# Optimization experiments

Measured on AMD Instinct MI355X. Metric: run time of the kernel, lower is better.

## Reference

```python
"""Hybrid chunk-causal streaming-encoder block (1 layer) with parallel gated token mixers.

Inputs:
  x : (BATCH, SEQ, D_MODEL) float32 residual stream
  p : (DEPTH, BATCH, SEQ, 256) float32 per-layer input embeddings
  plus per-layer parameters stacked along a leading DEPTH axis and a final norm gain.
Output: (BATCH, SEQ, D_MODEL) float32.

Per layer:
  h = RMSNorm(x)
  one combined input projection h @ w_in -> [diff q | diff k | diff v | MLA c_q | MLA c_kv | MLA k_rope | gate A | gate B]
  branch A: differential attention (partial rotary on first quarter of head dims, theta 5e5)
  branch B: multi-head latent attention (low-rank q and kv, decoupled shared rotary key)
  each branch projected to D_MODEL, merged by per-channel sigmoid gates, one output projection, residual add
  SwiGLU FFN (pre-RMSNorm), residual add
  per-layer embedding: (p[i] @ w_ple) * sigmoid(RMSNorm(x) @ w_ple_gate + b), residual add
Final RMSNorm.
All attention is chunk-causal: key chunk index <= query chunk index (CHUNK = 64).
"""
import math
import jax, jax.numpy as jnp
from jax import lax
import numpy as np

D_MODEL = 1024
BATCH = 16
SEQ = 2048
DEPTH = 1

CHUNK = 64
Q_BLOCK = 128
NORM_EPS = 1e-6
NEG_INF = -1e30

DIFF_HEAD_DIM = 64
DIFF_HEADS = D_MODEL // (2 * DIFF_HEAD_DIM)
DIFF_V_DIM = 2 * DIFF_HEAD_DIM
DIFF_ROT_DIM = DIFF_HEAD_DIM // 4
ROPE_THETA = 500000.0

MLA_HEADS = 8
MLA_NOPE_DIM = 64
MLA_ROPE_DIM = 32
MLA_V_DIM = 64
MLA_Q_LORA = 3 * D_MODEL // 8
MLA_KV_LORA = D_MODEL // 4
MLA_ROPE_THETA = 10000.0

FFN_HIDDEN = ((8 * D_MODEL + 3 * 256 - 1) // (3 * 256)) * 256

PLE_DIM = 256

IN_SPLITS = (
    2 * DIFF_HEADS * DIFF_HEAD_DIM,
    2 * DIFF_HEADS * DIFF_HEAD_DIM,
    DIFF_HEADS * DIFF_V_DIM,
    MLA_Q_LORA,
    MLA_KV_LORA,
    MLA_ROPE_DIM,
    D_MODEL,
    D_MODEL,
)
IN_COLS = sum(IN_SPLITS)
IN_SPLIT_POINTS = [int(c) for c in np.cumsum(IN_SPLITS)[:-1]]


def rmsnorm(x, g):
    xf = x.astype(jnp.float32)
    y = xf * lax.rsqrt(jnp.mean(xf * xf, axis=-1, keepdims=True) + NORM_EPS)
    return (y * g.astype(jnp.float32)).astype(x.dtype)


def apply_rope(x, rot_dim, theta):
    """Rotary (rotate-half) on the first rot_dim channels of x: (B, S, H, d)."""
    seq = x.shape[1]
    half = rot_dim // 2
    pos = jnp.arange(seq, dtype=jnp.float32)
    inv_freq = theta ** (-(jnp.arange(0, rot_dim, 2, dtype=jnp.float32) / rot_dim))
    ang = pos[:, None] * inv_freq[None, :]
    cos = jnp.cos(ang)[None, :, None, :]
    sin = jnp.sin(ang)[None, :, None, :]
    xr = x[..., :rot_dim].astype(jnp.float32)
    x1, x2 = xr[..., :half], xr[..., half:]
    rot = jnp.concatenate([x1 * cos - x2 * sin, x2 * cos + x1 * sin], axis=-1).astype(x.dtype)
    return jnp.concatenate([rot, x[..., rot_dim:]], axis=-1)


def chunk_mask(q_start, seq):
    """(Q_BLOCK, seq) boolean: key chunk <= query chunk."""
    q_chunk = (q_start + jnp.arange(Q_BLOCK)) // CHUNK
    k_chunk = jnp.arange(seq) // CHUNK
    return k_chunk[None, :] <= q_chunk[:, None]


def masked_softmax(scores, mask):
    s = jnp.where(mask, scores.astype(jnp.float32), NEG_INF)
    return jax.nn.softmax(s, axis=-1)


def blocks_to_seq(o):
    """(NB, B, H, Q_BLOCK, d) -> (B, S, H, d)."""
    nb, b, h, qb, d = o.shape
    return jnp.transpose(o, (1, 0, 3, 2, 4)).reshape(b, nb * qb, h, d)


def diff_attention(q1, q2, k1, k2, v, lam):
    """q*, k*: (B, H, S, d); v: (B, H, S, 2d); lam: scalar. Returns (B, S, H, 2d)."""
    seq = q1.shape[2]
    scale = DIFF_HEAD_DIM ** -0.5

    def block(i):
        s0 = i * Q_BLOCK
        mask = chunk_mask(s0, seq)
        qb1 = lax.dynamic_slice_in_dim(q1, s0, Q_BLOCK, axis=2)
        qb2 = lax.dynamic_slice_in_dim(q2, s0, Q_BLOCK, axis=2)
        a1 = masked_softmax(jnp.einsum('bhqd,bhkd->bhqk', qb1, k1).astype(jnp.float32) * scale, mask)
        a2 = masked_softmax(jnp.einsum('bhqd,bhkd->bhqk', qb2, k2).astype(jnp.float32) * scale, mask)
        w = (a1 - lam * a2).astype(v.dtype)
        return jnp.einsum('bhqk,bhkd->bhqd', w, v)

    return blocks_to_seq(lax.map(block, jnp.arange(seq // Q_BLOCK)))


def mla_attention(q_nope, q_rope, k_nope, k_rope, v):
    """q_nope,k_nope: (B,H,S,dn); q_rope: (B,H,S,dr); k_rope: (B,S,dr) shared; v: (B,H,S,dv)."""
    seq = q_nope.shape[2]
    scale = (MLA_NOPE_DIM + MLA_ROPE_DIM) ** -0.5

    def block(i):
        s0 = i * Q_BLOCK
        mask = chunk_mask(s0, seq)
        qn = lax.dynamic_slice_in_dim(q_nope, s0, Q_BLOCK, axis=2)
        qr = lax.dynamic_slice_in_dim(q_rope, s0, Q_BLOCK, axis=2)
        s = (jnp.einsum('bhqd,bhkd->bhqk', qn, k_nope).astype(jnp.float32)
             + jnp.einsum('bhqr,bkr->bhqk', qr, k_rope).astype(jnp.float32)) * scale
        a = masked_softmax(s, mask).astype(v.dtype)
        return jnp.einsum('bhqk,bhkd->bhqd', a, v)

    return blocks_to_seq(lax.map(block, jnp.arange(seq // Q_BLOCK)))


def setup_inputs(seed: int = 0) -> dict:
    key = jax.random.key(seed)
    ks = jax.random.split(key, 32)
    f32 = jnp.float32

    def nrm(k, shape, scale):
        return jax.random.normal(k, shape, f32) * scale

    def gain(k, shape):
        return 1.0 + 0.05 * jax.random.normal(k, shape, f32)

    L, D = DEPTH, D_MODEL
    return {
        "x": nrm(ks[0], (BATCH, SEQ, D), 1.0),
        "p": nrm(ks[1], (DEPTH, BATCH, SEQ, PLE_DIM), 1.0),
        "attn_norm": gain(ks[2], (L, D)),
        "w_in": nrm(ks[3], (L, D, IN_COLS), D ** -0.5),
        "b_gate": nrm(ks[4], (L, 2, D), 0.1),
        "lam_q1": nrm(ks[5], (L, DIFF_HEAD_DIM), 0.1),
        "lam_k1": nrm(ks[6], (L, DIFF_HEAD_DIM), 0.1),
        "lam_q2": nrm(ks[7], (L, DIFF_HEAD_DIM), 0.1),
        "lam_k2": nrm(ks[8], (L, DIFF_HEAD_DIM), 0.1),
        "diff_subln": gain(ks[9], (L, DIFF_V_DIM)),
        "w_o_diff": nrm(ks[10], (L, DIFF_HEADS * DIFF_V_DIM, D), (DIFF_HEADS * DIFF_V_DIM) ** -0.5),
        "q_norm": gain(ks[11], (L, MLA_Q_LORA)),
        "w_uq": nrm(ks[12], (L, MLA_Q_LORA, MLA_HEADS * (MLA_NOPE_DIM + MLA_ROPE_DIM)), MLA_Q_LORA ** -0.5),
        "kv_norm": gain(ks[13], (L, MLA_KV_LORA)),
        "w_ukv": nrm(ks[14], (L, MLA_KV_LORA, MLA_HEADS * (MLA_NOPE_DIM + MLA_V_DIM)), MLA_KV_LORA ** -0.5),
        "w_o_mla": nrm(ks[15], (L, MLA_HEADS * MLA_V_DIM, D), (MLA_HEADS * MLA_V_DIM) ** -0.5),
        "w_out": nrm(ks[16], (L, D, D), D ** -0.5),
        "ffn_norm": gain(ks[17], (L, D)),
        "w_ffn_gate": nrm(ks[18], (L, D, FFN_HIDDEN), D ** -0.5),
        "w_ffn_up": nrm(ks[19], (L, D, FFN_HIDDEN), D ** -0.5),
        "w_ffn_down": nrm(ks[20], (L, FFN_HIDDEN, D), FFN_HIDDEN ** -0.5),
        "ple_norm": gain(ks[21], (L, D)),
        "w_ple_gate": nrm(ks[22], (L, D, D), D ** -0.5),
        "b_ple_gate": nrm(ks[23], (L, D), 0.1),
        "w_ple": nrm(ks[24], (L, PLE_DIM, D), PLE_DIM ** -0.5),
        "final_norm": gain(ks[25], (D,)),
    }


def reference(x, p, attn_norm, w_in, b_gate, lam_q1, lam_k1, lam_q2, lam_k2, diff_subln,
              w_o_diff, q_norm, w_uq, kv_norm, w_ukv, w_o_mla, w_out, ffn_norm,
              w_ffn_gate, w_ffn_up, w_ffn_down, ple_norm, w_ple_gate, b_ple_gate, w_ple,
              final_norm):
    B, S, _ = x.shape
    for i in range(DEPTH):
        h = rmsnorm(x, attn_norm[i])
        proj = jnp.einsum('bsd,dc->bsc', h, w_in[i])
        dq, dk, dv, cq, ckv, kr, ga, gb = jnp.split(proj, IN_SPLIT_POINTS, axis=-1)

        dq = apply_rope(dq.reshape(B, S, 2 * DIFF_HEADS, DIFF_HEAD_DIM), DIFF_ROT_DIM, ROPE_THETA)
        dk = apply_rope(dk.reshape(B, S, 2 * DIFF_HEADS, DIFF_HEAD_DIM), DIFF_ROT_DIM, ROPE_THETA)
        dq = jnp.transpose(dq.reshape(B, S, DIFF_HEADS, 2, DIFF_HEAD_DIM), (3, 0, 2, 1, 4))
        dk = jnp.transpose(dk.reshape(B, S, DIFF_HEADS, 2, DIFF_HEAD_DIM), (3, 0, 2, 1, 4))
        dv = jnp.transpose(dv.reshape(B, S, DIFF_HEADS, DIFF_V_DIM), (0, 2, 1, 3))
        lam_init = 0.8 - 0.6 * math.exp(-0.3 * i)
        lam = (jnp.exp(jnp.sum(lam_q1[i].astype(jnp.float32) * lam_k1[i].astype(jnp.float32)))
               - jnp.exp(jnp.sum(lam_q2[i].astype(jnp.float32) * lam_k2[i].astype(jnp.float32)))
               + lam_init)
        od = diff_attention(dq[0], dq[1], dk[0], dk[1], dv, lam)
        od = rmsnorm(od, diff_subln[i]) * (1.0 - lam_init)
        out_a = jnp.einsum('bsc,cd->bsd', od.reshape(B, S, DIFF_HEADS * DIFF_V_DIM), w_o_diff[i])

        q = jnp.einsum('bsr,rc->bsc', rmsnorm(cq, q_norm[i]), w_uq[i])
        q = q.reshape(B, S, MLA_HEADS, MLA_NOPE_DIM + MLA_ROPE_DIM)
        q_nope = jnp.transpose(q[..., :MLA_NOPE_DIM], (0, 2, 1, 3))
        q_rope = jnp.transpose(apply_rope(q[..., MLA_NOPE_DIM:], MLA_ROPE_DIM, MLA_ROPE_THETA), (0, 2, 1, 3))
        kv = jnp.einsum('bsr,rc->bsc', rmsnorm(ckv, kv_norm[i]), w_ukv[i])
        kv = kv.reshape(B, S, MLA_HEADS, MLA_NOPE_DIM + MLA_V_DIM)
        k_nope = jnp.transpose(kv[..., :MLA_NOPE_DIM], (0, 2, 1, 3))
        v_mla = jnp.transpose(kv[..., MLA_NOPE_DIM:], (0, 2, 1, 3))
        k_rope = apply_rope(kr[:, :, None, :], MLA_ROPE_DIM, MLA_ROPE_THETA)[:, :, 0, :]
        om = mla_attention(q_nope, q_rope, k_nope, k_rope, v_mla)
        out_b = jnp.einsum('bsc,cd->bsd', om.reshape(B, S, MLA_HEADS * MLA_V_DIM), w_o_mla[i])

        merged = jax.nn.sigmoid(ga + b_gate[i, 0]) * out_a + jax.nn.sigmoid(gb + b_gate[i, 1]) * out_b
        x = x + jnp.einsum('bsd,de->bse', merged, w_out[i])

        h = rmsnorm(x, ffn_norm[i])
        hid = jax.nn.silu(jnp.einsum('bsd,df->bsf', h, w_ffn_gate[i])) * jnp.einsum('bsd,df->bsf', h, w_ffn_up[i])
        x = x + jnp.einsum('bsf,fd->bsd', hid, w_ffn_down[i])

        h = rmsnorm(x, ple_norm[i])
        gate = jax.nn.sigmoid(jnp.einsum('bsd,de->bse', h, w_ple_gate[i]) + b_ple_gate[i])
        x = x + jnp.einsum('bsp,pd->bsd', p[i], w_ple[i]) * gate

    return rmsnorm(x, final_norm)
```

## Files before the change

kernel.hip:

```cpp
#include <hip/hip_runtime.h>
#include <hip/hip_cooperative_groups.h>
#include <cstdio>
#include <cstdint>
namespace cg = cooperative_groups;

constexpr int M_TOK = 32768, SEQ_LEN = 2048;
constexpr float NEPS = 1e-6f;
constexpr float LOG2E_F = 1.4426950408889634f;
constexpr float QS_D = 0.125f * LOG2E_F;
constexpr float QS_M = 0.10206207261596575f * LOG2E_F;
namespace pg8 {
#define PG8_LAS __attribute__((address_space(3)))
typedef unsigned short bf16_t;
typedef short bf16x8 __attribute__((ext_vector_type(8)));
typedef float f32x4 __attribute__((ext_vector_type(4)));
typedef unsigned u32x4 __attribute__((ext_vector_type(4)));
constexpr int BM = 256, BK = 64, HALF = 128, HTB = HALF * BK * 2  , STAGE_BYTES = 8 * HTB, NXCD = 8, WGM = 8;

__host__ __device__ __forceinline__ int lds_byte(int r, int c) { const int st = (r >> 4) * 2 + (c >> 5), rr = r & 15, cc = c & 31, ob = rr * 64 + cc * 2; return st * 1024 + (ob ^ (((ob >> 9) & 1) << 5)); }
__host__ __device__ __forceinline__ void stage_rc(int b, int& R, int& C) { const int st = b / 1024, sb = b % 1024, swz = sb ^ (((sb >> 9) & 1) << 5); R = (st >> 1) * 16 + swz / 64; C = (st & 1) * 32 + (swz % 64) / 2; }
__host__ __device__ __forceinline__ int perm32(int rho) { const int n = rho >> 4, i = rho & 15; return 8 * (i >> 2) + 4 * n + (i & 3); }

struct Unit { int pm, pn; };
struct Gemm { const bf16_t* A; const bf16_t* Bt; int M, N, K; };
// ... 296 lines not shown
            const char* a2 = last ? nA : cA + (size_t)(t + 2) * kstep; const char* b2 = last ? nB : cB + (size_t)(t + 2) * kstep;
            const char* a3 = a2 + kstep; const char* b3 = b2 + kstep;
            if (last && has_next) S.a_ready(nxt);
            if constexpr (SP2) {
            PG8_LDB(B0, 0, 0); PG8_LDB(B1, 0, 1); PG8_SCHED; PG8_LDA(At, 0, 0); PG8_STAGE(PG8_SA(1, 1), a1 + hstep, voffA);
            PG8_WAIT_V(8); PG8_WAIT_L(0); PG8_BAR; PG8_MMA(0, 0, At, B0); PG8_MMA(0, 1, At, B1); PG8_BAR; PG8_SCHED;
            PG8_LDA(At, 0, 1); PG8_STAGE(PG8_SB(0, 0), b2, voffB); PG8_STAGE(PG8_SB(0, 1), b2 + hstep, voffB); PG8_STAGE(PG8_SA(0, 0), a2, voffA);
            PG8_WAIT_V(8); PG8_WAIT_L(0); PG8_BAR; PG8_MMA(1, 0, At, B0); PG8_MMA(1, 1, At, B1); PG8_BAR; PG8_SCHED;
            PG8_LDB(B0, 1, 0); PG8_LDB(B1, 1, 1); PG8_SCHED; PG8_LDA(At, 1, 0); PG8_STAGE(PG8_SA(0, 1), a2 + hstep, voffA);
            PG8_WAIT_V(8); PG8_WAIT_L(0); PG8_BAR; PG8_MMA(0, 0, At, B0); PG8_MMA(0, 1, At, B1); PG8_BAR; PG8_SCHED;
            PG8_LDA(At, 1, 1); PG8_STAGE(PG8_SB(1, 0), b3, voffB); PG8_STAGE(PG8_SB(1, 1), b3 + hstep, voffB); PG8_STAGE(PG8_SA(1, 0), a3, voffA);
            PG8_WAIT_V(8); PG8_WAIT_L(0); PG8_BAR; PG8_MMA(1, 0, At, B0); PG8_MMA(1, 1, At, B1); PG8_BAR; PG8_SCHED;
            } else {
            PG8_LDB(B0, 0, 0); PG8_SCHED; PG8_LDA(At, 0, 0); PG8_STAGE(PG8_SA(1, 1), a1 + hstep, voffA);
            PG8_WAIT_L(8); PG8_BAR; PG8_WAIT_L(0); PG8_MMA(0, 0, At, B0); PG8_BAR; PG8_SCHED;
            PG8_LDB(B1, 0, 1); PG8_STAGE(PG8_SB(0, 0), b2, voffB);
            PG8_BAR; PG8_WAIT_L(0); PG8_MMA(0, 1, At, B1); PG8_BAR;
            PG8_LDA(At, 0, 1); PG8_STAGE(PG8_SA(0, 0), a2, voffA);
            PG8_BAR; PG8_WAIT_L(0); PG8_MMA(1, 0, At, B0); PG8_BAR; PG8_SCHED;
            PG8_STAGE(PG8_SB(0, 1), b2 + hstep, voffB);
            PG8_WAIT_V(6); PG8_BAR; PG8_MMA(1, 1, At, B1); PG8_BAR;
            PG8_LDB(B0, 1, 0); PG8_SCHED; PG8_LDA(At, 1, 0); PG8_STAGE(PG8_SA(0, 1), a2 + hstep, voffA);
            PG8_WAIT_L(8); PG8_BAR; PG8_WAIT_L(0); PG8_MMA(0, 0, At, B0); PG8_BAR; PG8_SCHED;
            PG8_LDB(B1, 1, 1); PG8_STAGE(PG8_SB(1, 0), b3, voffB);
            PG8_BAR; PG8_WAIT_L(0); PG8_MMA(0, 1, At, B1); PG8_BAR;
            PG8_LDA(At, 1, 1); PG8_STAGE(PG8_SA(1, 0), a3, voffA);
            PG8_BAR; PG8_WAIT_L(0); PG8_MMA(1, 0, At, B0); PG8_BAR; PG8_SCHED;
            PG8_STAGE(PG8_SB(1, 1), b3 + hstep, voffB);
            PG8_WAIT_V(6); PG8_BAR; PG8_MMA(1, 1, At, B1); PG8_BAR;
            }
        }
        if constexpr (ALIGN_EPI) { if (wr == 0) PG8_BAR; }
        if constexpr (!Epi::AFTER_DRAIN) { E(acc, cur, wr, wc, fr, fq); S.done(cur); }
        if (!has_next) break;
#pragma unroll
        for (int a = 0; a < 2; ++a)
#pragma unroll
            for (int b = 0; b < 2; ++b)
#pragma unroll
                for (int m = 0; m < 4; ++m)
#pragma unroll
                    for (int n = 0; n < 2; ++n) acc[a][b][m][n] = (f32x4){0.f, 0.f, 0.f, 0.f};
        cur = nxt; cA = nA; cB = nB; ++ui;
        if constexpr (ALIGN_EPI) { if (wr == 1) PG8_BAR; }
    }
    PG8_WAIT_V(0);
    if constexpr (!ALIGN_EPI) { if (wr == 0) PG8_BAR; }
    PG8_BAR;
    if constexpr (Epi::AFTER_DRAIN) { E.fused(acc, cur, wr, wc, fr, fq, lds, wid, lane); S.done(cur); }
#undef PG8_SA
#undef PG8_SB
#undef PG8_STAGE
#undef PG8_LDA
#undef PG8_LDB
#undef PG8_MMA
#undef PG8_WAIT_V
#undef PG8_WAIT_L
#undef PG8_BAR
#undef PG8_SCHED
}
}
namespace att {
#define ATT_LAS __attribute__((address_space(3)))
typedef unsigned short bf16_t;
typedef short bf16x8 __attribute__((ext_vector_type(8)));
typedef short s16x4 __attribute__((ext_vector_type(4)));
typedef float f32x16 __attribute__((ext_vector_type(16)));
typedef float f32x4 __attribute__((ext_vector_type(4)));
typedef unsigned u32x4 __attribute__((ext_vector_type(4)));
typedef unsigned u32x2 __attribute__((ext_vector_type(2)));
constexpr int KB0 = 0, KBSZ = 12288, VB0 = 24576, VBSZ = 16384;
__device__ __forceinline__ float swap_max(float m) { auto rr = __builtin_amdgcn_permlane32_swap(__float_as_uint(m), __float_as_uint(m), false, false); return fmaxf(__uint_as_float(rr[0]), __uint_as_float(rr[1])); }
__device__ __forceinline__ float swap_sum(float m) { auto rr = __builtin_amdgcn_permlane32_swap(__float_as_uint(m), __float_as_uint(m), false, false); return __uint_as_float(rr[0]) + __uint_as_float(rr[1]); }
__device__ __forceinline__ s16x4 vtr(const ATT_LAS char* p) { return __builtin_bit_cast(s16x4, __builtin_amdgcn_ds_read_tr16_b64_v4i16((ATT_LAS s16x4*)p)); }
__device__ __forceinline__ float max3f(float a, float b, float c) { float r; asm("v_max3_f32 %0, %1, %2, %3" : "=v"(r) : "v"(a), "v"(b), "v"(c)); return r; }
__device__ __forceinline__ int crow(int r, int hi) { return (r & 3) + 8 * (r >> 2) + 4 * hi; }

template <int DQK, int DV, bool MLA>
__device__ __forceinline__ void attn_pass(ATT_LAS char* lds, const bf16_t* qp, const bf16_t* kg, const bf16_t* krg, const bf16_t* vg, int NT, int myNT, f32x16 (&o)[DV / 32], float& linv) {
    int tid_ = threadIdx.x; asm volatile("" : "+v"(tid_)); const int tid = tid_, lane = tid & 63, wid = __builtin_amdgcn_readfirstlane(tid >> 6), r32 = lane & 31, hi = lane >> 5;
    bf16x8 qr[DQK / 16];
#pragma unroll
    for (int d0 = 0; d0 < DQK / 16; ++d0) qr[d0] = *(const bf16x8*)(qp + d0 * 16);
    const bf16_t* ksrc = kg + (size_t)lane * 1024 + wid * 8;
    const bf16_t* krsrc = krg + (size_t)lane * 32 + (wid & 3) * 8;
    const bf16_t* vsrc = vg + (size_t)(16 * (wid & 3) + (lane >> 2)) * 1024 + (wid >> 2) * 32 + (lane & 3) * 8;
    const int sto = wid * 1024 + lane * 16;
    u32x4 kr0 = {0u, 0u, 0u, 0u}, kr1 = kr0, vr0 = kr0, vr1 = kr0;
#define ATT_LOAD(t) do { kr0 = *(const u32x4*)(ksrc + (size_t)(t) * 65536); if (MLA) { if (wid < 4) kr1 = *(const u32x4*)(krsrc + (size_t)(t) * 2048); } \
        vr0 = *(const u32x4*)(vsrc + (size_t)(t) * 65536); if (DV == 128) vr1 = *(const u32x4*)(vsrc + (size_t)(t) * 65536 + 64); } while (0)
#define ATT_STORE(b) do { *(ATT_LAS u32x4*)(lds + KB0 + (b) * KBSZ + sto) = kr0; if (MLA) { if (wid < 4) *(ATT_LAS u32x4*)(lds + KB0 + (b) * KBSZ + 8192 + sto) = kr1; } \
        *(ATT_LAS u32x4*)(lds + VB0 + (b) * VBSZ + sto) = vr0; if (DV == 128) *(ATT_LAS u32x4*)(lds + VB0 + (b) * VBSZ + 8192 + sto) = vr1; } while (0)
#pragma unroll
    for (int i = 0; i < DV / 32; ++i)
#pragma unroll
        for (int r = 0; r < 16; ++r) o[i][r] = 0.f;
    float mref = 0.f, lsum = 0.f;
    ATT_LOAD(0); ATT_STORE(0); __syncthreads();
    for (int t = 0; t < NT; ++t) {
        const int b = t & 1;
        if (t + 1 < NT) ATT_LOAD(t + 1);
        if (t < myNT) {
            const ATT_LAS char* kp = lds + KB0 + b * KBSZ + hi * 1024 + r32 * 16;
            f32x16 p0, p1;
#pragma unroll
            for (int r = 0; r < 16; ++r) { p0[r] = -mref; p1[r] = -mref; }
#pragma unroll
            for (int d0 = 0; d0 < DQK / 16; ++d0) {
                const bf16x8 k0 = *(const ATT_LAS bf16x8*)(kp + d0 * 2048), k1 = *(const ATT_LAS bf16x8*)(kp + d0 * 2048 + 512);
                p0 = __builtin_amdgcn_mfma_f32_32x32x16_bf16(k0, qr[d0], p0, 0, 0, 0);
                p1 = __builtin_amdgcn_mfma_f32_32x32x16_bf16(k1, qr[d0], p1, 0, 0, 0);
            }
            asm volatile("s_nop 15\n\ts_nop 7" : "+v"(p0), "+v"(p1));
            float mxa = max3f(p0[0], p0[1], p1[0]), mxb = max3f(p0[2], p0[3], p1[1]); mxa = max3f(mxa, p1[2], p1[3]);
#pragma unroll
            for (int r = 4; r < 16; r += 4) { mxa = max3f(mxa, p0[r], p0[r + 1]); mxb = max3f(mxb, p0[r + 2], p0[r + 3]); mxa = max3f(mxa, p1[r], p1[r + 1]); mxb = max3f(mxb, p1[r + 2], p1[r + 3]); }
            float mx = swap_max(max3f(mxa, mxb, mxb));
            if (__any(mx > 8.f)) {
                const float dl = fmaxf(mx, 0.f), al = __builtin_amdgcn_exp2f(-dl);
                lsum *= al;
#pragma unroll
                for (int i = 0; i < DV / 32; ++i)
#pragma unroll
                    for (int r = 0; r < 16; ++r) o[i][r] *= al;
#pragma unroll
                for (int r = 0; r < 16; ++r) { p0[r] -= dl; p1[r] -= dl; }
                mref += dl;
            }
            float ls = 0.f;
#pragma unroll
            for (int r = 0; r < 16; ++r) { p0[r] = __builtin_amdgcn_exp2f(p0[r]); p1[r] = __builtin_amdgcn_exp2f(p1[r]); ls += p0[r] + p1[r]; }
            lsum += ls;
            u32x4 pw[4];
#pragma unroll
            for (int j = 0; j < 4; ++j) { pw[0][j] = pg8::pk2(p0[2 * j], p0[2 * j + 1]); pw[1][j] = pg8::pk2(p0[8 + 2 * j], p0[9 + 2 * j]); pw[2][j] = pg8::pk2(p1[2 * j], p1[2 * j + 1]); pw[3][j] = pg8::pk2(p1[8 + 2 * j], p1[9 + 2 * j]); }
            const ATT_LAS char* vp = lds + VB0 + b * VBSZ + ((lane >> 4) & 1) * 32 + (lane & 3) * 8 + (4 * hi + ((lane & 15) >> 2)) * 64;
#pragma unroll
            for (int i = 0; i < DV / 32; ++i)
#pragma unroll
                for (int ks = 0; ks < 4; ++ks) {
                    const s16x4 lo = vtr(vp + i * 4096 + ks * 1024), hh = vtr(vp + i * 4096 + ks * 1024 + 512);
                    const bf16x8 vf = {lo[0], lo[1], lo[2], lo[3], hh[0], hh[1], hh[2], hh[3]};
                    o[i] = __builtin_amdgcn_mfma_f32_32x32x16_bf16(vf, __builtin_bit_cast(bf16x8, pw[ks]), o[i], 0, 0, 0);
                }
        }
        if (t + 1 < NT) ATT_STORE(b ^ 1);
        __syncthreads();
    }
    linv = __builtin_amdgcn_rcpf(swap_sum(lsum));
#undef ATT_LOAD
#undef ATT_STORE
}

__device__ __forceinline__ void diff_unit(ATT_LAS char* lds, int b, int h, int qb, const bf16_t* QD, const bf16_t* KD, const bf16_t* VD, bf16_t* OD, const float* subln, float lam) {
    int tid_ = threadIdx.x; asm volatile("" : "+v"(tid_)); const int tid = tid_, lane = tid & 63, wid = __builtin_amdgcn_readfirstlane(tid >> 6), r32 = lane & 31, hi = lane >> 5;
    const size_t row0 = (size_t)b * SEQ_LEN, qrow = row0 + qb * 256 + wid * 32 + r32;
    const int NT = 4 * qb + 4, myNT = 4 * qb + (wid >> 1) + 1;
    f32x16 o1[4], o2[4]; float li1, li2;
    attn_pass<64, 128, false>(lds, QD + qrow * 1024 + (2 * h) * 64 + hi * 8, KD + row0 * 1024 + (2 * h) * 64, nullptr, VD + row0 * 1024 + h * 128, NT, myNT, o1, li1);
    attn_pass<64, 128, false>(lds, QD + qrow * 1024 + (2 * h + 1) * 64 + hi * 8, KD + row0 * 1024 + (2 * h + 1) * 64, nullptr, VD + row0 * 1024 + h * 128, NT, myNT, o2, li2);
    const float c2 = lam * li2; float ss = 0.f;
#pragma unroll
    for (int i = 0; i < 4; ++i)
#pragma unroll
        for (int r = 0; r < 16; ++r) { const float v = o1[i][r] * li1 - o2[i][r] * c2; o1[i][r] = v; ss += v * v; }
    ss = swap_sum(ss);
    const float rstd = __builtin_amdgcn_rsqf(ss * (1.f / 128.f) + NEPS) * 0.8f;
    bf16_t* op = OD + qrow * 1024 + h * 128 + 4 * hi;
#pragma unroll
    for (int i = 0; i < 4; ++i)
#pragma unroll
        for (int rq = 0; rq < 4; ++rq) { const int dv = 32 * i + 8 * rq; const f32x4 g = *(const f32x4*)(subln + dv + 4 * hi);
            u32x2 w; w.x = pg8::pk2(o1[i][4 * rq] * rstd * g[0], o1[i][4 * rq + 1] * rstd * g[1]); w.y = pg8::pk2(o1[i][4 * rq + 2] * rstd * g[2], o1[i][4 * rq + 3] * rstd * g[3]);
            *(u32x2*)(op + dv) = w; }
}
__device__ __forceinline__ void mla_unit(ATT_LAS char* lds, int b, int h, int qb, const bf16_t* QM, const bf16_t* KVM, const bf16_t* KR, bf16_t* OM) {
    int tid_ = threadIdx.x; asm volatile("" : "+v"(tid_)); const int tid = tid_, lane = tid & 63, wid = __builtin_amdgcn_readfirstlane(tid >> 6), r32 = lane & 31, hi = lane >> 5;
    const size_t row0 = (size_t)b * SEQ_LEN, qrow = row0 + qb * 256 + wid * 32 + r32;
    const int NT = 4 * qb + 4, myNT = 4 * qb + (wid >> 1) + 1;
    f32x16 o[2]; float li;
    attn_pass<96, 64, true>(lds, QM + qrow * 768 + h * 96 + hi * 8, KVM + row0 * 1024 + h * 128, KR + row0 * 32, KVM + row0 * 1024 + h * 128 + 64, NT, myNT, o, li);
    bf16_t* op = OM + qrow * 512 + h * 64 + 4 * hi;
#pragma unroll
    for (int i = 0; i < 2; ++i)
#pragma unroll
        for (int rq = 0; rq < 4; ++rq) { const int dv = 32 * i + 8 * rq;
            u32x2 w; w.x = pg8::pk2(o[i][4 * rq] * li, o[i][4 * rq + 1] * li); w.y = pg8::pk2(o[i][4 * rq + 2] * li, o[i][4 * rq + 3] * li);
            *(u32x2*)(op + dv) = w; }
}
}
#define LAS __attribute__((address_space(3)))
typedef unsigned short bf16;
typedef float f32x4 __attribute__((ext_vector_type(4)));
typedef unsigned v4u __attribute__((ext_vector_type(4)));
typedef unsigned v2u __attribute__((ext_vector_type(2)));
constexpr int NWAVES = 8, LDS_BYTES = 147456;
constexpr size_t MiB = 1ull << 20;
constexpr size_t WS_TABD = 0, WS_TABM = 128 * 1024, WS_LAM = 384 * 1024, WS_BAR = 512 * 1024;
constexpr size_t WS_SSQ = 1 * MiB, WS_SSKV = 2 * MiB, WS_SS1 = 3 * MiB, WS_SS2 = 5 * MiB, WS_SS3 = 7 * MiB;
constexpr size_t WS_WIN = 10 * MiB, WS_WGU = WS_WIN + 5888ull * 1024 * 2, WS_WDN = WS_WGU + 5632ull * 1024 * 2, WS_WOD = WS_WDN + 1024ull * 2816 * 2, WS_WOUT = WS_WOD + 2 * MiB,
                 WS_WPG = WS_WOUT + 2 * MiB, WS_WOM = WS_WPG + 2 * MiB, WS_WUQ = WS_WOM + 1 * MiB, WS_WUKV = WS_WUQ + 768ull * 384 * 2, WS_WPLE = WS_WUKV + 1024ull * 256 * 2, WS_WEND = WS_WPLE + 1024ull * 256 * 2;
static_assert(WS_WEND <= 47 * MiB, "weights");
constexpr size_t WS_PB = 47 * MiB;
constexpr size_t WS_XN = 64 * MiB, WS_QM = 64 * MiB, WS_X1B = 64 * MiB;
constexpr size_t WS_QD = 128 * MiB, WS_KD = 192 * MiB, WS_VD = 256 * MiB, WS_KVM = 320 * MiB;
constexpr size_t WS_T = 192 * MiB, WS_MG = 320 * MiB;
constexpr size_t WS_HID = 128 * MiB, WS_X2B = 304 * MiB;
constexpr size_t WS_X3B = 384 * MiB, WS_T2B = 448 * MiB;
constexpr size_t WS_CKV = 384 * MiB, WS_CQ = 400 * MiB, WS_KR = 424 * MiB, WS_OM = 426 * MiB;
constexpr size_t WS_END = 512 * MiB;

#define XB_TMO      128
#define XB_XCNT(j)  (256  + 64 * (j))
#define XB_XSUB(j)  (1280 + 64 * (j))
#define XB_XGEN(j)  (2304 + 64 * (j))
#define XB_TOP      3328
#define XB_TOPGEN   3392
#define XCD_BAR_WORDS 3456
#define XB_SPIN_CAP (1u << 18)

__device__ __forceinline__ unsigned xb_ld(unsigned* p)              { return __hip_atomic_load(p, __ATOMIC_RELAXED, __HIP_MEMORY_SCOPE_AGENT); }
__device__ __forceinline__ unsigned xb_add(unsigned* p, unsigned v) { return __hip_atomic_fetch_add(p, v, __ATOMIC_RELAXED, __HIP_MEMORY_SCOPE_AGENT); }
__device__ __forceinline__ unsigned xb_xcc_id() { return (unsigned)__builtin_amdgcn_s_getreg((3 << 11) | 20) & 0xFu; }
#define XB_SPIN(cond, bar) do { unsigned _sp = 0; while (cond) { __builtin_amdgcn_s_sleep(1); \
    if ((++_sp & 255u) == 0u) { if (xb_ld(&(bar)[XB_TMO])) break; if (_sp > XB_SPIN_CAP) { atomicAdd(&(bar)[XB_TMO], 1u); break; } } } } while (0)

struct XcdBarrier {
    unsigned* bar; unsigned x;
    volatile LAS unsigned* st;
};

__device__ __forceinline__ XcdBarrier xcd_barrier_post(unsigned* bar, volatile LAS unsigned* st) {
    XcdBarrier b; b.bar = bar; b.x = xb_xcc_id(); b.st = st;
    if (threadIdx.x == 0) (void)xb_add(&bar[XB_XCNT(b.x)], 1u);
    return b;
}
__device__ __forceinline__ void xcd_barrier_complete(unsigned* bar, unsigned x, unsigned& nloc, unsigned& nx) {
    const unsigned G = gridDim.x * gridDim.y * gridDim.z;
    unsigned sum, cnt, mine, sp = 0u;
    for (;;) {
        sum = 0u; cnt = 0u; mine = 0u;
#pragma unroll
        for (unsigned j = 0; j < 16; ++j) { const unsigned c = xb_ld(&bar[XB_XCNT(j)]); sum += c; cnt += (c > 0u) ? 1u : 0u; mine = (j == x) ? c : mine; }
        if (sum == G) break;
        __builtin_amdgcn_s_sleep(1);
        if ((++sp & 255u) == 0u) { if (xb_ld(&bar[XB_TMO])) break; if (sp > XB_SPIN_CAP) { atomicAdd(&bar[XB_TMO], 1u); break; } }
    }
    nloc = mine > 0u ? mine : 1u; nx = cnt > 0u ? cnt : 1u;
}

__device__ __forceinline__ void xcd_barrier(const XcdBarrier& b) {
    asm volatile("s_waitcnt vmcnt(0)" ::: "memory");
    __syncthreads();
    if (threadIdx.x == 0) {
        unsigned* bar = b.bar;
        __builtin_amdgcn_s_waitcnt(0);
        unsigned nloc = b.st[0], nx = b.st[1];
        if (nloc == 0u) { xcd_barrier_complete(bar, b.x, nloc, nx); b.st[0] = nloc; b.st[1] = nx; }
        const unsigned old = xb_add(&bar[XB_XSUB(b.x)], 1u);
        const unsigned gen = old / nloc;
        if (old + 1u == (gen + 1u) * nloc) {
            __builtin_amdgcn_fence(__ATOMIC_RELEASE, "agent");
            asm volatile("s_waitcnt vmcnt(0)" ::: "memory");
            const unsigned og = xb_add(&bar[XB_TOP], 1u);
            const unsigned tg = og / nx;
            if (og + 1u == (tg + 1u) * nx) xb_add(&bar[XB_TOPGEN], 1u);
            else XB_SPIN(xb_ld(&bar[XB_TOPGEN]) == tg, bar);
            __builtin_amdgcn_fence(__ATOMIC_ACQUIRE, "agent");
            xb_add(&bar[XB_XGEN(b.x)], 1u);
            asm volatile("s_waitcnt vmcnt(0)" ::: "memory");
        } else {
            XB_SPIN(xb_ld(&bar[XB_XGEN(b.x)]) == gen, bar);
            __builtin_amdgcn_fence(__ATOMIC_ACQUIRE, "agent");
            asm volatile("s_waitcnt vmcnt(0)" ::: "memory");
        }
    }
    __syncthreads();
}

struct Args {
    const float *x, *p, *attn_norm, *w_in, *b_gate, *lam_q1, *lam_k1, *lam_q2, *lam_k2, *diff_subln, *w_o_diff, *q_norm, *w_uq, *kv_norm, *w_ukv, *w_o_mla, *w_out, *ffn_norm,
        *w_ffn_gate, *w_ffn_up, *w_ffn_down, *ple_norm, *w_ple_gate, *b_ple_gate, *w_ple, *final_norm;
    float* out; unsigned char* ws;
};

__device__ __forceinline__ float wave_sum(float v) {
#pragma unroll
    for (int o = 1; o < 64; o <<= 1) v += __shfl_xor(v, o);
    return v;
}
__device__ __forceinline__ void wprep_item(int kind, const float* W, const float* W2, int ld, int K, int Nout, const float* gain, bf16* WT, int item, LAS float* scr, int lane) {
    const int nnb = Nout / 32, kb = item / nnb, nb = item % nnb, k0 = kb * 64, n0 = nb * 32, nl = lane & 31, ks = lane >> 5, n = n0 + nl;
    const float* base = W; int col = n;
    if (kind == 1) {
        if (n < 2048) { const int hl = n & 63; col = (n & ~63) + (hl < 16 ? ((hl & 1) ? (hl >> 1) + 8 : (hl >> 1)) : hl); }
        else if (n < 3072) col = n;
        else if (n < 5120) col = 3744 + (n - 3072);
        else if (n < 5376) col = 3456 + (n - 5120);
        else if (n < 5760) col = 3072 + (n - 5376);
        else if (n < 5792) { const int hl = n - 5760; col = 3712 + ((hl & 1) ? (hl >> 1) + 16 : (hl >> 1)); }
        else col = -1;
    } else if (kind == 2) { const int h = n / 96, hl = n % 96; int s = hl; if (hl >= 64) { const int r = hl - 64; s = 64 + ((r & 1) ? (r >> 1) + 16 : (r >> 1)); } col = h * 96 + s;
    } else if (kind == 3) { const int pn = n >> 8, r = n & 255; if (r < 128) col = pn * 128 + r; else { base = W2; col = pn * 128 + (r - 128); } }
    const float* src = base + (size_t)(k0 + ks) * ld + (col >= 0 ? col : 0);
    float v[32];
#pragma unroll
    for (int i = 0; i < 32; ++i) v[i] = src[(size_t)(2 * i) * ld];
    if (col < 0) {
#pragma unroll
        for (int i = 0; i < 32; ++i) v[i] = 0.f;
    }
    if (gain) { const float* gp = gain + k0 + ks;
#pragma unroll
        for (int i = 0; i < 32; ++i) v[i] *= gp[2 * i]; }
// ... 206 lines not shown
```

Measured before the change: 1.823 ms.

## Fuse both differential-attention passes into one loop sharing K/V tiles

Replaces the two sequential attn_pass calls in diff_unit with one fused loop. The loop loads both K heads and the shared V tile once per step, runs two online softmaxes, and accumulates both outputs with the same V fragments. This halves V loads from global and LDS and halves the loop and barrier overhead for the differential branch. In exchange it doubles accumulator register pressure (o1 and o2 live together), which may cut occupancy or cause spills, and it uses a new LDS layout for Q images.

```diff
diff --git a/kernel.hip b/kernel.hip
--- a/kernel.hip
+++ b/kernel.hip
@@ -472,14 +472,88 @@
 #undef ATT_STORE
 }
 
+__device__ __forceinline__ void qk_softmax64(const ATT_LAS char* kbuf, const ATT_LAS char* qimg, float& mref, float& lsum, f32x16 (&o)[4], u32x4 (&pw)[4], int r32, int hi) {
+    const ATT_LAS char* kp = kbuf + hi * 1024 + r32 * 16;
+    f32x16 p0, p1;
+#pragma unroll
+    for (int r = 0; r < 16; ++r) { p0[r] = -mref; p1[r] = -mref; }
+#pragma unroll
+    for (int d0 = 0; d0 < 4; ++d0) {
+        const bf16x8 k0 = *(const ATT_LAS bf16x8*)(kp + d0 * 2048), k1 = *(const ATT_LAS bf16x8*)(kp + d0 * 2048 + 512), q = *(const ATT_LAS bf16x8*)(qimg + d0 * 1024);
+        p0 = __builtin_amdgcn_mfma_f32_32x32x16_bf16(k0, q, p0, 0, 0, 0);
+        p1 = __builtin_amdgcn_mfma_f32_32x32x16_bf16(k1, q, p1, 0, 0, 0);
+    }
+    asm volatile("s_nop 15\n\ts_nop 7" : "+v"(p0), "+v"(p1));
+    float mxa = max3f(p0[0], p0[1], p1[0]), mxb = max3f(p0[2], p0[3], p1[1]); mxa = max3f(mxa, p1[2], p1[3]);
+#pragma unroll
+    for (int r = 4; r < 16; r += 4) { mxa = max3f(mxa, p0[r], p0[r + 1]); mxb = max3f(mxb, p0[r + 2], p0[r + 3]); mxa = max3f(mxa, p1[r], p1[r + 1]); mxb = max3f(mxb, p1[r + 2], p1[r + 3]); }
+    const float mx = swap_max(max3f(mxa, mxb, mxb));
+    if (__any(mx > 8.f)) {
+        const float dl = fmaxf(mx, 0.f), al = __builtin_amdgcn_exp2f(-dl);
+        lsum *= al;
+#pragma unroll
+        for (int i = 0; i < 4; ++i)
+#pragma unroll
+            for (int r = 0; r < 16; ++r) o[i][r] *= al;
+#pragma unroll
+        for (int r = 0; r < 16; ++r) { p0[r] -= dl; p1[r] -= dl; }
+        mref += dl;
+    }
+    float ls = 0.f;
+#pragma unroll
+    for (int r = 0; r < 16; ++r) { p0[r] = __builtin_amdgcn_exp2f(p0[r]); p1[r] = __builtin_amdgcn_exp2f(p1[r]); ls += p0[r] + p1[r]; }
+    lsum += ls;
+#pragma unroll
+    for (int j = 0; j < 4; ++j) { pw[0][j] = pg8::pk2(p0[2 * j], p0[2 * j + 1]); pw[1][j] = pg8::pk2(p0[8 + 2 * j], p0[9 + 2 * j]); pw[2][j] = pg8::pk2(p1[2 * j], p1[2 * j + 1]); pw[3][j] = pg8::pk2(p1[8 + 2 * j], p1[9 + 2 * j]); }
+}
 __device__ __forceinline__ void diff_unit(ATT_LAS char* lds, int b, int h, int qb, const bf16_t* QD, const bf16_t* KD, const bf16_t* VD, bf16_t* OD, const float* subln, float lam) {
     int tid_ = threadIdx.x; asm volatile("" : "+v"(tid_)); const int tid = tid_, lane = tid & 63, wid = __builtin_amdgcn_readfirstlane(tid >> 6), r32 = lane & 31, hi = lane >> 5;
     const size_t row0 = (size_t)b * SEQ_LEN, qrow = row0 + qb * 256 + wid * 32 + r32;
     const int NT = 4 * qb + 4, myNT = 4 * qb + (wid >> 1) + 1;
-    f32x16 o1[4], o2[4]; float li1, li2;
-    attn_pass<64, 128, false>(lds, QD + qrow * 1024 + (2 * h) * 64 + hi * 8, KD + row0 * 1024 + (2 * h) * 64, nullptr, VD + row0 * 1024 + h * 128, NT, myNT, o1, li1);
-    attn_pass<64, 128, false>(lds, QD + qrow * 1024 + (2 * h + 1) * 64 + hi * 8, KD + row0 * 1024 + (2 * h + 1) * 64, nullptr, VD + row0 * 1024 + h * 128, NT, myNT, o2, li2);
-    const float c2 = lam * li2; float ss = 0.f;
+    constexpr int DKB0 = 0, DKBSZ = 16384, DVB0 = 32768, DVBSZ = 16384;
+    ATT_LAS char* qimg = lds + 65536 + wid * 8192 + hi * 512 + r32 * 16;
+    { const bf16_t* qp = QD + qrow * 1024 + (2 * h) * 64 + hi * 8;
+#pragma unroll
+      for (int d0 = 0; d0 < 4; ++d0) { *(ATT_LAS bf16x8*)(qimg + d0 * 1024) = *(const bf16x8*)(qp + d0 * 16); *(ATT_LAS bf16x8*)(qimg + 4096 + d0 * 1024) = *(const bf16x8*)(qp + 64 + d0 * 16); } }
+    const bf16_t* ksrc = KD + row0 * 1024 + (2 * h) * 64 + (size_t)lane * 1024 + wid * 8;
+    const bf16_t* vsrc = VD + row0 * 1024 + h * 128 + (size_t)(16 * (wid & 3) + (lane >> 2)) * 1024 + (wid >> 2) * 32 + (lane & 3) * 8;
+    const int sto = wid * 1024 + lane * 16;
+    const int vlane = ((lane >> 4) & 1) * 32 + (lane & 3) * 8 + (4 * hi + ((lane & 15) >> 2)) * 64;
+    u32x4 ka, kb, va, vb;
+#define DF_LOAD(t) do { ka = *(const u32x4*)(ksrc + (size_t)(t) * 65536); kb = *(const u32x4*)(ksrc + (size_t)(t) * 65536 + 64); va = *(const u32x4*)(vsrc + (size_t)(t) * 65536); vb = *(const u32x4*)(vsrc + (size_t)(t) * 65536 + 64); } while (0)
+#define DF_STORE(bf) do { *(ATT_LAS u32x4*)(lds + DKB0 + (bf) * DKBSZ + sto) = ka; *(ATT_LAS u32x4*)(lds + DKB0 + (bf) * DKBSZ + 8192 + sto) = kb; \
+        *(ATT_LAS u32x4*)(lds + DVB0 + (bf) * DVBSZ + sto) = va; *(ATT_LAS u32x4*)(lds + DVB0 + (bf) * DVBSZ + 8192 + sto) = vb; } while (0)
+    f32x16 o1[4], o2[4];
+#pragma unroll
+    for (int i = 0; i < 4; ++i)
+#pragma unroll
+        for (int r = 0; r < 16; ++r) { o1[i][r] = 0.f; o2[i][r] = 0.f; }
+    float m1 = 0.f, l1 = 0.f, m2 = 0.f, l2 = 0.f;
+    DF_LOAD(0); DF_STORE(0); __syncthreads();
+    for (int t = 0; t < NT; ++t) {
+        const int bf = t & 1;
+        if (t + 1 < NT) DF_LOAD(t + 1);
+        if (t < myNT) {
+            u32x4 pwa[4], pwb[4];
+            qk_softmax64(lds + DKB0 + bf * DKBSZ, qimg, m1, l1, o1, pwa, r32, hi);
+            qk_softmax64(lds + DKB0 + bf * DKBSZ + 8192, qimg + 4096, m2, l2, o2, pwb, r32, hi);
+            const ATT_LAS char* vp = lds + DVB0 + bf * DVBSZ + vlane;
+#pragma unroll
+            for (int i = 0; i < 4; ++i)
+#pragma unroll
+                for (int ks = 0; ks < 4; ++ks) {
+                    const s16x4 lo = vtr(vp + i * 4096 + ks * 1024), hh = vtr(vp + i * 4096 + ks * 1024 + 512);
+                    const bf16x8 vf = {lo[0], lo[1], lo[2], lo[3], hh[0], hh[1], hh[2], hh[3]};
+                    o1[i] = __builtin_amdgcn_mfma_f32_32x32x16_bf16(vf, __builtin_bit_cast(bf16x8, pwa[ks]), o1[i], 0, 0, 0);
+                    o2[i] = __builtin_amdgcn_mfma_f32_32x32x16_bf16(vf, __builtin_bit_cast(bf16x8, pwb[ks]), o2[i], 0, 0, 0);
+                }
+        }
+        if (t + 1 < NT) DF_STORE(bf ^ 1);
+        __syncthreads();
+    }
+#undef DF_LOAD
+#undef DF_STORE
+    const float li1 = __builtin_amdgcn_rcpf(swap_sum(l1)), c2 = lam * __builtin_amdgcn_rcpf(swap_sum(l2)); float ss = 0.f;
 #pragma unroll
     for (int i = 0; i < 4; ++i)
 #pragma unroll
```

After: 1.779 ms. 2.4% less time.
